# Kernel optimization log

Measured on AMD Instinct MI355X. Metric: run time of the kernel, lower is better.

## Reference

```python
"""Hybrid decoder trunk: DEPTH layers, each with parallel head groups (Hymba-style) of three causal token mixers fed by one combined input projection and merged by one output projection, followed by a squared-ReLU MLP.

Inputs: x (BATCH, SEQ, D_MODEL) float32 plus per-layer parameters stacked on a leading DEPTH axis.
Output: (BATCH, SEQ, D_MODEL).

Per layer:
  h = RMSNorm(x); z = h @ w_in, columns split into
    [q | k | v] for dilated sliding-window attention (6 heads, ALiBi),
    [a | gate] for the Conformer convolution module (GLU -> causal depthwise conv 31 -> LayerNorm -> swish),
    [gate | x] for the Griffin recurrent block (GeLU gate * RG-LRU(causal conv4(x))).
  x = x + concat(attn, conv, lru) @ w_out
  x = x + relu(RMSNorm(x) @ w_up)^2 @ w_down
Final RMSNorm.
"""
import jax, jax.numpy as jnp
from jax import lax
import numpy as np

D_MODEL = 1024
BATCH = 32
SEQ = 2048
DEPTH = 2

HEAD_DIM = D_MODEL // 16
ATTN_HEADS = 6
ATTN_WIDTH = ATTN_HEADS * HEAD_DIM
ATTN_PATTERNS = ((128, 1), (512, 4), (2048, 16))
HEADS_PER_PATTERN = ATTN_HEADS // len(ATTN_PATTERNS)
CONV_GROUPS = 4
CONV_WIDTH = CONV_GROUPS * HEAD_DIM
CONV_TAPS = 31
LRU_HEADS = 6
LRU_WIDTH = LRU_HEADS * HEAD_DIM
LRU_CONV_TAPS = 4
LRU_C = 8.0
MIX_WIDTH = ATTN_WIDTH + CONV_WIDTH + LRU_WIDTH
D_FF = 4 * D_MODEL
RMS_EPS = 1e-6
LN_EPS = 1e-5

Q0 = 0
K0 = Q0 + ATTN_WIDTH
V0 = K0 + ATTN_WIDTH
CA0 = V0 + ATTN_WIDTH
CG0 = CA0 + CONV_WIDTH
LG0 = CG0 + CONV_WIDTH
LX0 = LG0 + LRU_WIDTH
IN_COLS = LX0 + LRU_WIDTH


def rmsnorm(x, g):
    xf = x.astype(jnp.float32)
    y = xf * lax.rsqrt(jnp.mean(xf * xf, axis=-1, keepdims=True) + RMS_EPS)
    return y.astype(x.dtype) * g


def layernorm(x, g, b):
    xf = x.astype(jnp.float32)
    mu = jnp.mean(xf, axis=-1, keepdims=True)
    var = jnp.mean(jnp.square(xf - mu), axis=-1, keepdims=True)
    y = (xf - mu) * lax.rsqrt(var + LN_EPS)
    return y.astype(x.dtype) * g + b


def alibi_slopes(n):
    return jnp.asarray(2.0 ** (-8.0 * np.arange(1, n + 1) / n), dtype=jnp.float32)


def causal_depthwise_conv(x, w, b):
    K, C = w.shape
    y = lax.conv_general_dilated(x, w[:, None, :], window_strides=(1,), padding=[(K - 1, 0)],
                                 dimension_numbers=("NWC", "WIO", "NWC"), feature_group_count=C)
    return y + b


def dilated_window_attention(q, k, v, slopes, window, dilation):
    """Causal attention of query t to keys t, t-d, t-2d, ..., t-window (d = dilation).
    Positions are regrouped by residue mod d (strided gather); within each residue
    sub-sequence this is a band of window//d steps, evaluated on blocks of window//d
    queries against their own and the previous block of keys.
    q, k, v: (B, S, H, Dh); slopes: (H,). Returns out (B, S, H, Dh) f32, lse (B, S, H) f32."""
    B, S, H, Dh = q.shape
    W = window // dilation
    L = S // dilation
    nb = -(-L // W)
    Lp = nb * W

    def to_blocks(t):
        t = t.reshape(B, L, dilation, H, Dh).transpose(0, 2, 3, 1, 4)
        t = jnp.pad(t, ((0, 0), (0, 0), (0, 0), (0, Lp - L), (0, 0)))
        return t.reshape(B, dilation, H, nb, W, Dh)

    def with_prev(t):
        prev = jnp.pad(t, ((0, 0), (0, 0), (0, 0), (1, 0), (0, 0), (0, 0)))[:, :, :, :-1]
        return jnp.concatenate([prev, t], axis=4)

    qb = to_blocks(q)
    kb = with_prev(to_blocks(k))
    vb = with_prev(to_blocks(v))
    s = jnp.einsum("brhnqc,brhnkc->brhnqk", qb, kb).astype(jnp.float32) * (Dh ** -0.5)
    qi = jnp.arange(W)[:, None]
    kj = jnp.arange(2 * W)[None, :]
    dist = qi + W - kj
    band = (dist >= 0) & (dist <= W)
    has_prev = (jnp.arange(nb)[:, None, None] > 0) | (kj[None] >= W)
    valid = band[None] & has_prev
    bias = -slopes[:, None, None] * (dilation * dist).astype(jnp.float32)[None]
    s = jnp.where(valid[None, None, None], s + bias[None, None, :, None], -jnp.inf)
    m = jnp.max(s, axis=-1, keepdims=True)
    p = jnp.exp(s - m)
    l = jnp.sum(p, axis=-1, keepdims=True)
    o = jnp.einsum("brhnqk,brhnkc->brhnqc", p, vb.astype(jnp.float32)) / l
    lse = (m + jnp.log(l))[..., 0]
    o = o.reshape(B, dilation, H, Lp, Dh)[:, :, :, :L].transpose(0, 3, 1, 2, 4).reshape(B, S, H, Dh)
    lse = lse.reshape(B, dilation, H, Lp)[..., :L].transpose(0, 3, 1, 2).reshape(B, S, H)
    return o, lse


def attention_mixer(q, k, v):
    B, S = q.shape[:2]
    slopes = alibi_slopes(ATTN_HEADS)
    outs, lses = [], []
    for g, (window, dilation) in enumerate(ATTN_PATTERNS):
        sl = slice(g * HEADS_PER_PATTERN, (g + 1) * HEADS_PER_PATTERN)
        o, lse = dilated_window_attention(q[:, :, sl], k[:, :, sl], v[:, :, sl], slopes[sl], window, dilation)
        outs.append(o)
        lses.append(lse)
    o = jnp.stack(outs, axis=2)
    lse = jnp.stack(lses, axis=2)
    alpha = jax.nn.softmax(lse, axis=2)
    return (o * alpha[..., None]).reshape(B, S, ATTN_WIDTH).astype(q.dtype)


def conv_module(a, gate, dw_w, dw_b, ln_g, ln_b):
    u = a * jax.nn.sigmoid(gate)
    u = causal_depthwise_conv(u, dw_w, dw_b)
    u = layernorm(u, ln_g, ln_b)
    return jax.nn.silu(u)


def rg_lru(x, w_a, b_a, w_x, b_x, lam):
    B, S, C = x.shape
    xh = x.reshape(B, S, LRU_HEADS, C // LRU_HEADS)
    r = jax.nn.sigmoid(jnp.einsum("bshi,hio->bsho", xh, w_a).reshape(B, S, C) + b_a)
    i = jax.nn.sigmoid(jnp.einsum("bshi,hio->bsho", xh, w_x).reshape(B, S, C) + b_x)
    log_a = -LRU_C * r.astype(jnp.float32) * jax.nn.softplus(-lam.astype(jnp.float32))
    a = jnp.exp(log_a)
    b = jnp.sqrt(-jnp.expm1(2.0 * log_a)) * (i * x).astype(jnp.float32)

    def combine(left, right):
        a1, b1 = left
        a2, b2 = right
        return a1 * a2, a2 * b1 + b2

    _, h = lax.associative_scan(combine, (a, b), axis=1)
    return h.astype(x.dtype)


def recurrent_mixer(gate, xr, cw, cb, w_a, b_a, w_x, b_x, lam):
    u = causal_depthwise_conv(xr, cw, cb)
    return jax.nn.gelu(gate) * rg_lru(u, w_a, b_a, w_x, b_x, lam)


def hybrid_layer(x, norm1_g, w_in, conv_dw_w, conv_dw_b, conv_ln_g, conv_ln_b,
                 lru_conv_w, lru_conv_b, lru_wa, lru_ba, lru_wx, lru_bx, lru_lambda,
                 w_out, norm2_g, w_up, w_down):
    B, S, _ = x.shape
    h = rmsnorm(x, norm1_g)
    z = jnp.einsum("bsd,dc->bsc", h, w_in)
    q = z[..., Q0:K0].reshape(B, S, ATTN_HEADS, HEAD_DIM)
    k = z[..., K0:V0].reshape(B, S, ATTN_HEADS, HEAD_DIM)
    v = z[..., V0:CA0].reshape(B, S, ATTN_HEADS, HEAD_DIM)
    y_attn = attention_mixer(q, k, v)
    y_conv = conv_module(z[..., CA0:CG0], z[..., CG0:LG0], conv_dw_w, conv_dw_b, conv_ln_g, conv_ln_b)
    y_lru = recurrent_mixer(z[..., LG0:LX0], z[..., LX0:IN_COLS], lru_conv_w, lru_conv_b,
                            lru_wa, lru_ba, lru_wx, lru_bx, lru_lambda)
    mix = jnp.concatenate([y_attn, y_conv, y_lru], axis=-1)
    x = x + jnp.einsum("bsc,cd->bsd", mix, w_out)
    h2 = rmsnorm(x, norm2_g)
    ff = jnp.square(jax.nn.relu(jnp.einsum("bsd,df->bsf", h2, w_up)))
    return x + jnp.einsum("bsf,fd->bsd", ff, w_down)


def setup_inputs(seed: int = 0) -> dict:
    key = jax.random.key(seed)
    ks = jax.random.split(key, 20)
    n = jax.random.normal
    f32 = jnp.float32
    x = n(ks[0], (BATCH, SEQ, D_MODEL), f32)
    norm1_g = 1.0 + 0.02 * n(ks[1], (DEPTH, D_MODEL), f32)
    w_in = n(ks[2], (DEPTH, D_MODEL, IN_COLS), f32) * D_MODEL ** -0.5
    conv_dw_w = n(ks[3], (DEPTH, CONV_TAPS, CONV_WIDTH), f32) * CONV_TAPS ** -0.5
    conv_dw_b = 0.02 * n(ks[4], (DEPTH, CONV_WIDTH), f32)
    conv_ln_g = 1.0 + 0.02 * n(ks[5], (DEPTH, CONV_WIDTH), f32)
    conv_ln_b = 0.02 * n(ks[6], (DEPTH, CONV_WIDTH), f32)
    lru_conv_w = n(ks[7], (DEPTH, LRU_CONV_TAPS, LRU_WIDTH), f32) * LRU_CONV_TAPS ** -0.5
    lru_conv_b = 0.02 * n(ks[8], (DEPTH, LRU_WIDTH), f32)
    blk = LRU_WIDTH // LRU_HEADS
    lru_wa = n(ks[9], (DEPTH, LRU_HEADS, blk, blk), f32) * blk ** -0.5
    lru_ba = 0.02 * n(ks[10], (DEPTH, LRU_WIDTH), f32)
    lru_wx = n(ks[11], (DEPTH, LRU_HEADS, blk, blk), f32) * blk ** -0.5
    lru_bx = 0.02 * n(ks[12], (DEPTH, LRU_WIDTH), f32)
    a_c = jax.random.uniform(ks[13], (DEPTH, LRU_WIDTH), f32, 0.9, 0.999)
    a0 = a_c ** (1.0 / LRU_C)
    lru_lambda = jnp.log(a0) - jnp.log1p(-a0)
    w_out = n(ks[14], (DEPTH, MIX_WIDTH, D_MODEL), f32) * MIX_WIDTH ** -0.5
    norm2_g = 1.0 + 0.02 * n(ks[15], (DEPTH, D_MODEL), f32)
    w_up = n(ks[16], (DEPTH, D_MODEL, D_FF), f32) * D_MODEL ** -0.5
    w_down = n(ks[17], (DEPTH, D_FF, D_MODEL), f32) * D_FF ** -0.5
    final_g = 1.0 + 0.02 * n(ks[18], (D_MODEL,), f32)
    return {"x": x, "norm1_g": norm1_g, "w_in": w_in, "conv_dw_w": conv_dw_w, "conv_dw_b": conv_dw_b,
            "conv_ln_g": conv_ln_g, "conv_ln_b": conv_ln_b, "lru_conv_w": lru_conv_w, "lru_conv_b": lru_conv_b,
            "lru_wa": lru_wa, "lru_ba": lru_ba, "lru_wx": lru_wx, "lru_bx": lru_bx, "lru_lambda": lru_lambda,
            "w_out": w_out, "norm2_g": norm2_g, "w_up": w_up, "w_down": w_down, "final_g": final_g}


def reference(x, norm1_g, w_in, conv_dw_w, conv_dw_b, conv_ln_g, conv_ln_b, lru_conv_w, lru_conv_b,
              lru_wa, lru_ba, lru_wx, lru_bx, lru_lambda, w_out, norm2_g, w_up, w_down, final_g):
    for l in range(DEPTH):
        x = hybrid_layer(x, norm1_g[l], w_in[l], conv_dw_w[l], conv_dw_b[l], conv_ln_g[l], conv_ln_b[l],
                         lru_conv_w[l], lru_conv_b[l], lru_wa[l], lru_ba[l], lru_wx[l], lru_bx[l], lru_lambda[l],
                         w_out[l], norm2_g[l], w_up[l], w_down[l])
    return rmsnorm(x, final_g)
```

## Files before the change

### kernel.hip

```cpp
#include <hip/hip_runtime.h>
#include <hip/hip_cooperative_groups.h>
#include <cstdio>
#include <cstdint>
namespace cg = cooperative_groups;

#ifndef ONE_LAUNCH
#define ONE_LAUNCH 1
#endif

#define LAS __attribute__((address_space(3)))
typedef unsigned short bf16_t;
typedef short bf16x8 __attribute__((ext_vector_type(8)));
typedef float f32x4 __attribute__((ext_vector_type(4)));
typedef float f32x2 __attribute__((ext_vector_type(2)));
typedef unsigned u32x4 __attribute__((ext_vector_type(4)));
typedef unsigned u32x2 __attribute__((ext_vector_type(2)));
typedef short v4i16_t __attribute__((ext_vector_type(4)));
typedef unsigned long long u64;

constexpr int DM = 1024, BATCH = 32, SEQ = 2048, M = BATCH * SEQ;
constexpr int HD = 64, AW = 384, CW = 256, LW = 384, INC = 2432, INP = 2560, FF = 4096;
constexpr int Q0 = 0, K0 = 384, V0 = 768, CA0 = 1152, CG0 = 1408, LG0 = 1664, LX0 = 2048;
constexpr float RMS_EPS = 1e-6f, LN_EPS = 1e-5f;
constexpr float LOG2E = 1.4426950408889634f, LN2 = 0.6931471805599453f;

constexpr size_t MiB = 1u << 20;
constexpr size_t WS_CTR = 0, WS_BAR = 65536;
constexpr size_t WS_CTR_UNUSED = 0;
constexpr size_t WS_W = 2 * MiB, W_LAYER = 23 * MiB;
constexpr size_t WO_IN = 0, WO_OUT = 5 * MiB, WO_UP = 7 * MiB, WO_DN = 15 * MiB;
constexpr size_t WS_SSQ = 48 * MiB;
constexpr size_t WS_LSE = 51 * MiB;
constexpr size_t WS_XB = 53 * MiB;
constexpr size_t WS_BIG = 181 * MiB;
constexpr size_t WS_Z = WS_BIG, WS_MIX = WS_BIG + 304 * MiB, WS_AO = WS_BIG + 432 * MiB;
constexpr size_t WS_Y2 = WS_BIG + 480 * MiB, WS_SUM = WS_BIG + 528 * MiB;
constexpr size_t WS_WTG = 1 * MiB;
constexpr size_t WS_END = WS_BIG + 530 * MiB;
constexpr int N_LRUC = 6 * BATCH * 16, N_ATT = BATCH * 96;

constexpr int LDS_BYTES = 147456;
constexpr int MISC_OFF = 131072;

__device__ __forceinline__ float bf_lo(unsigned w) { return __uint_as_float(w << 16); }
__device__ __forceinline__ float bf_hi(unsigned w) { return __uint_as_float(w & 0xffff0000u); }
__device__ __forceinline__ float bf2f(bf16_t b) { return __uint_as_float((unsigned)b << 16); }
__device__ __forceinline__ unsigned f2bf(float f) { unsigned u = __float_as_uint(f); return (u + 0x7fffu + ((u >> 16) & 1u)) >> 16; }
__device__ __forceinline__ unsigned pk2(float lo, float hi) { return f2bf(lo) | (f2bf(hi) << 16); }
__device__ __forceinline__ unsigned cvt_pk_bf16(float lo, float hi) { unsigned r; asm volatile("v_cvt_pk_bf16_f32 %0, %1, %2" : "=v"(r) : "v"(lo), "v"(hi)); return r; }
__device__ __forceinline__ float sigmoidf_(float x) { return __builtin_amdgcn_rcpf(1.f + __expf(-x)); }
__device__ __forceinline__ float wave_sum(float v) {
#pragma unroll
    for (int o = 1; o < 64; o <<= 1) v += __shfl_xor(v, o);
    return v;
}
__device__ __forceinline__ float rinv_from(u64 v) { return rsqrtf((float)v * (1.0f / 16777216.0f) * (1.0f / 1024.0f) + RMS_EPS); }

namespace pg8 {
constexpr int BM = 256, BK = 64, HALF = 128, HTB = HALF * BK * 2, STAGE_BYTES = 8 * HTB, NXCD = 8, WGM = 8;
__host__ __device__ __forceinline__ int lds_byte(int r, int c) { const int st = (r >> 4) * 2 + (c >> 5), rr = r & 15, cc = c & 31, ob = rr * 64 + cc * 2; return st * 1024 + (ob ^ (((ob >> 9) & 1) << 5)); }
__host__ __device__ __forceinline__ void stage_rc(int b, int& R, int& C) { const int st = b / 1024, sb = b % 1024, swz = sb ^ (((sb >> 9) & 1) << 5); R = (st >> 1) * 16 + swz / 64; C = (st & 1) * 32 + (swz % 64) / 2; }
__host__ __device__ __forceinline__ int perm32(int rho) { const int n = rho >> 4, i = rho & 15; return 8 * (i >> 2) + 4 * n + (i & 3); }

struct Unit { int pm, pn; };
struct Gemm { const bf16_t* A; const bf16_t* Bt; int M, N, K; };

struct StaticOrder {
    int nM, nN, nwg, G, c;
    __host__ __device__ void init(int M_, int N_, int G_, int c_) { nM = M_ / BM; nN = N_ / BM; nwg = nM * nN; G = G_; c = c_; }
    __host__ __device__ bool next(int i, Unit& u) const {
        const long L = (long)i * G + c; if (L >= nwg) return false;
        int wgid = (int)L; { const int q = nwg / NXCD, r = nwg % NXCD, xcd = wgid % NXCD, off = wgid / NXCD; wgid = (xcd < r ? xcd * (q + 1) : r * (q + 1) + (xcd - r) * q) + off; }
        const int nig = WGM * nN, gid = wgid / nig, fm = gid * WGM, gsz = (nM - fm) < WGM ? (nM - fm) : WGM;
        u.pm = fm + ((wgid % nig) % gsz); u.pn = (wgid % nig) / gsz; return true;
    }
    __device__ __forceinline__ void a_ready(const Unit&) const {}
    __device__ __forceinline__ void done(const Unit&) const {}
};

template <int ACT> struct EpiRowScale {
    static constexpr bool PERM = true, AFTER_DRAIN = false;
    bf16_t* O; int ldc; const u64* ssq; int nvalid;
    __device__ __forceinline__ void operator()(const f32x4 (&acc)[2][2][4][2], const Unit& u, int wr, int wc, int fr, int fq) const {
        const int row0 = u.pm * BM + wr * 64 + fr; const int col0 = u.pn * BM + wc * 32 + 8 * fq;
        float rs[2][4];
        { const int ln = fr + 16 * fq; float rl[2];
#pragma unroll
          for (int ai = 0; ai < 2; ++ai) rl[ai] = rinv_from(ssq[u.pm * BM + ai * HALF + wr * 64 + ln]);
#pragma unroll
          for (int ai = 0; ai < 2; ++ai)
#pragma unroll
              for (int m = 0; m < 4; ++m) rs[ai][m] = __shfl(rl[ai], 16 * m + fr); }
        const bool two = (u.pn * BM + HALF < nvalid);
#pragma unroll
        for (int ai = 0; ai < 2; ++ai)
#pragma unroll
            for (int m = 0; m < 4; ++m) {
                const int row = row0 + ai * HALF + m * 16; const float s = rs[ai][m];
                bf16_t* rowp = O + (size_t)row * ldc + col0;
#pragma unroll
                for (int bj = 0; bj < 2; ++bj) {
                    if (bj == 0 || two) {
                        f32x4 v0 = acc[ai][bj][m][0] * s, v1 = acc[ai][bj][m][1] * s;
                        if (ACT == 1) {
#pragma unroll
                            for (int e = 0; e < 4; ++e) { float a = fmaxf(v0[e], 0.f), b = fmaxf(v1[e], 0.f); v0[e] = a * a; v1[e] = b * b; }
                        }
                        u32x4 w; w.x = cvt_pk_bf16(v0[0], v0[1]); w.y = cvt_pk_bf16(v0[2], v0[3]); w.z = cvt_pk_bf16(v1[0], v1[1]); w.w = cvt_pk_bf16(v1[2], v1[3]);
                        __builtin_nontemporal_store(w, (u32x4*)(rowp + bj * HALF));
                    }
                }
            }
    }
};
struct EpiResid {
    static constexpr bool PERM = true, AFTER_DRAIN = false;
    bf16_t* xb; u64* ssq;
    __device__ __forceinline__ void operator()(const f32x4 (&acc)[2][2][4][2], const Unit& u, int wr, int wc, int fr, int fq) const {
        const int col0 = u.pn * BM + wc * 32 + 8 * fq;
#pragma unroll
        for (int ai = 0; ai < 2; ++ai) {
            u32x4 bs[4][2]; float qs[4];
#pragma unroll
            for (int m = 0; m < 4; ++m) { const size_t off = (size_t)(u.pm * BM + ai * HALF + wr * 64 + m * 16 + fr) * DM + col0;
#pragma unroll
                for (int bj = 0; bj < 2; ++bj) bs[m][bj] = *(const u32x4*)(xb + off + bj * HALF); }
#pragma unroll
            for (int m = 0; m < 4; ++m) {
                const int row = u.pm * BM + ai * HALF + wr * 64 + m * 16 + fr; const size_t off = (size_t)row * DM + col0; float q = 0.f;
#pragma unroll
                for (int bj = 0; bj < 2; ++bj) {
                    const f32x4 a0 = acc[ai][bj][m][0], a1 = acc[ai][bj][m][1]; const u32x4 b4 = bs[m][bj];
                    const float o0 = bf_lo(b4.x) + a0[0], o1 = bf_hi(b4.x) + a0[1], o2 = bf_lo(b4.y) + a0[2], o3 = bf_hi(b4.y) + a0[3];
                    const float o4 = bf_lo(b4.z) + a1[0], o5 = bf_hi(b4.z) + a1[1], o6 = bf_lo(b4.w) + a1[2], o7 = bf_hi(b4.w) + a1[3];
                    q += ((o0 * o0 + o1 * o1) + (o2 * o2 + o3 * o3)) + ((o4 * o4 + o5 * o5) + (o6 * o6 + o7 * o7));
                    u32x4 w; w.x = cvt_pk_bf16(o0, o1); w.y = cvt_pk_bf16(o2, o3); w.z = cvt_pk_bf16(o4, o5); w.w = cvt_pk_bf16(o6, o7);
                    *(u32x4*)(xb + off + bj * HALF) = w;
                }
                q += __shfl_xor(q, 16); q += __shfl_xor(q, 32); qs[m] = q;
            }
            { const float mine = fq == 0 ? qs[0] : (fq == 1 ? qs[1] : (fq == 2 ? qs[2] : qs[3]));
              __hip_atomic_fetch_add(ssq + (u.pm * BM + ai * HALF + wr * 64 + 16 * fq + fr), (u64)(mine * 16777216.0f), __ATOMIC_RELAXED, __HIP_MEMORY_SCOPE_AGENT); }
            asm volatile("" ::: "memory");
        }
    }
};

template <class Epi, class Sched, bool ALIGN_EPI = false, bool SP2 = false>
__device__ __forceinline__ void gemm_phase(LAS unsigned char* lds, const Gemm g, const Sched& S, const Epi& E) {
    const int tid = threadIdx.x, wid = __builtin_amdgcn_readfirstlane(tid >> 6), lane = tid & 63, wr = wid >> 2, wc = wid & 3, fr = lane & 15, fq = lane >> 4;
    const int K = g.K, nt = K / BK;
    unsigned voffA[2], voffB[2];
#pragma unroll
    for (int i = 0; i < 2; ++i) { int R, C; stage_rc(tid * 16 + i * 8192, R, C); const int Rb = Epi::PERM ? ((R & ~31) + perm32(R & 31)) : R;
        voffA[i] = (unsigned)(R * K + C) * 2u; voffB[i] = (unsigned)(Rb * K + C) * 2u; }
    const size_t kstep = (size_t)(BK * 2);
    const size_t hstep = (size_t)HALF * K * 2;
    const size_t tstep = 2 * hstep;
    const unsigned ldsw = (unsigned)wid * 1024u;
    const int aoff = lds_byte(wr * 64 + fr, fq * 8), boff = lds_byte(wc * 32 + fr, fq * 8);
#define PG8_SA(b, h) (((b) * 2 + (h)) * HTB)
#define PG8_SB(b, h) ((4 + (b) * 2 + (h)) * HTB)
#define PG8_STAGE(bufoff, gbase, voff) do { _Pragma("unroll") for (int _i = 0; _i < 2; ++_i) \
        __builtin_amdgcn_global_load_lds((const unsigned*)((const char*)(gbase) + (voff)[_i]), (LAS unsigned*)(lds + (bufoff) + ldsw + _i * 8192), 16, 0, 0); } while (0)
#define PG8_LDA(dst, b, h) do { _Pragma("unroll") for (int m = 0; m < 4; ++m) _Pragma("unroll") for (int k = 0; k < 2; ++k) dst[m][k] = *(const LAS bf16x8*)(lds + PG8_SA(b, h) + aoff + m * 2048 + k * 1024); } while (0)
#define PG8_LDB(dst, b, h) do { _Pragma("unroll") for (int n = 0; n < 2; ++n) _Pragma("unroll") for (int k = 0; k < 2; ++k) dst[n][k] = *(const LAS bf16x8*)(lds + PG8_SB(b, h) + boff + n * 2048 + k * 1024); } while (0)
#define PG8_MMA(ai, bj, At, Bt) do { __builtin_amdgcn_s_setprio(1); _Pragma("unroll") for (int m = 0; m < 4; ++m) _Pragma("unroll") for (int n = 0; n < 2; ++n) _Pragma("unroll") for (int k = 0; k < 2; ++k) \
        acc[ai][bj][m][n] = __builtin_amdgcn_mfma_f32_16x16x32_bf16(Bt[n][k], At[m][k], acc[ai][bj][m][n], 0, 0, 0); __builtin_amdgcn_s_setprio(0); } while (0)
#define PG8_WAIT_V(n) asm volatile("s_waitcnt vmcnt(" #n ")" ::: "memory")
#define PG8_WAIT_L(n) asm volatile("s_waitcnt lgkmcnt(" #n ")" ::: "memory")
#define PG8_BAR __builtin_amdgcn_s_barrier()
#define PG8_SCHED __builtin_amdgcn_sched_barrier(0)
    Unit cur, nxt; int ui = 0;
    if (!S.next(0, cur)) return;
    f32x4 acc[2][2][4][2];
#pragma unroll
    for (int a = 0; a < 2; ++a)
#pragma unroll
        for (int b = 0; b < 2; ++b)
#pragma unroll
            for (int m = 0; m < 4; ++m)
#pragma unroll
                for (int n = 0; n < 2; ++n) acc[a][b][m][n] = (f32x4){0.f, 0.f, 0.f, 0.f};
    bf16x8 At[4][2], B0[2][2], B1[2][2];
    const char* cA = (const char*)g.A + (size_t)cur.pm * tstep; const char* cB = (const char*)g.Bt + (size_t)cur.pn * tstep;
    S.a_ready(cur);
    if constexpr (SP2) {
        PG8_STAGE(PG8_SB(0, 0), cB, voffB); PG8_STAGE(PG8_SB(0, 1), cB + hstep, voffB); PG8_STAGE(PG8_SA(0, 0), cA, voffA); PG8_STAGE(PG8_SA(0, 1), cA + hstep, voffA);
        if (wr == 1) PG8_BAR;
        PG8_WAIT_V(2); PG8_BAR;
        PG8_STAGE(PG8_SB(1, 0), cB + kstep, voffB); PG8_STAGE(PG8_SA(1, 0), cA + kstep, voffA); PG8_STAGE(PG8_SB(1, 1), cB + hstep + kstep, voffB);
        PG8_WAIT_V(6); PG8_BAR;
    } else {
        PG8_STAGE(PG8_SB(0, 0), cB, voffB); PG8_STAGE(PG8_SA(0, 0), cA, voffA); PG8_STAGE(PG8_SB(0, 1), cB + hstep, voffB); PG8_STAGE(PG8_SA(0, 1), cA + hstep, voffA);
        if (wr == 1) PG8_BAR;
        PG8_WAIT_V(4); PG8_BAR;
        PG8_STAGE(PG8_SB(1, 0), cB + kstep, voffB); PG8_STAGE(PG8_SA(1, 0), cA + kstep, voffA); PG8_STAGE(PG8_SB(1, 1), cB + hstep + kstep, voffB);
        PG8_WAIT_V(6); PG8_BAR;
    }
    for (;;) {
        const bool has_next = S.next(ui + 1, nxt);
        const char* nA = has_next ? (const char*)g.A + (size_t)nxt.pm * tstep : cA; const char* nB = has_next ? (const char*)g.Bt + (size_t)nxt.pn * tstep : cB;
        for (int t = 0; t < nt; t += 2) {
            const bool last = (t == nt - 2);
            const char* a1 = cA + (size_t)(t + 1) * kstep;
            const char* a2 = last ? nA : cA + (size_t)(t + 2) * kstep; const char* b2 = last ? nB : cB + (size_t)(t + 2) * kstep;
            const char* a3 = a2 + kstep; const char* b3 = b2 + kstep;
            if (last && has_next) S.a_ready(nxt);
            if constexpr (SP2) {
            PG8_LDB(B0, 0, 0); PG8_LDB(B1, 0, 1); PG8_SCHED; PG8_LDA(At, 0, 0); PG8_STAGE(PG8_SA(1, 1), a1 + hstep, voffA);
            PG8_WAIT_V(8); PG8_WAIT_L(0); PG8_BAR; PG8_MMA(0, 0, At, B0); PG8_MMA(0, 1, At, B1); PG8_BAR; PG8_SCHED;
            PG8_LDA(At, 0, 1); PG8_STAGE(PG8_SB(0, 0), b2, voffB); PG8_STAGE(PG8_SB(0, 1), b2 + hstep, voffB); PG8_STAGE(PG8_SA(0, 0), a2, voffA);
            PG8_WAIT_V(8); PG8_WAIT_L(0); PG8_BAR; PG8_MMA(1, 0, At, B0); PG8_MMA(1, 1, At, B1); PG8_BAR; PG8_SCHED;
            PG8_LDB(B0, 1, 0); PG8_LDB(B1, 1, 1); PG8_SCHED; PG8_LDA(At, 1, 0); PG8_STAGE(PG8_SA(0, 1), a2 + hstep, voffA);
            PG8_WAIT_V(8); PG8_WAIT_L(0); PG8_BAR; PG8_MMA(0, 0, At, B0); PG8_MMA(0, 1, At, B1); PG8_BAR; PG8_SCHED;
            PG8_LDA(At, 1, 1); PG8_STAGE(PG8_SB(1, 0), b3, voffB); PG8_STAGE(PG8_SB(1, 1), b3 + hstep, voffB); PG8_STAGE(PG8_SA(1, 0), a3, voffA);
            PG8_WAIT_V(8); PG8_WAIT_L(0); PG8_BAR; PG8_MMA(1, 0, At, B0); PG8_MMA(1, 1, At, B1); PG8_BAR; PG8_SCHED;
            } else {
            PG8_LDB(B0, 0, 0); PG8_SCHED; PG8_LDA(At, 0, 0); PG8_STAGE(PG8_SA(1, 1), a1 + hstep, voffA);
            PG8_WAIT_L(8); PG8_BAR; PG8_WAIT_L(0); PG8_MMA(0, 0, At, B0); PG8_BAR; PG8_SCHED;
// ... 35 lines not shown
#undef PG8_STAGE
#undef PG8_LDA
#undef PG8_LDB
#undef PG8_MMA
#undef PG8_WAIT_V
#undef PG8_WAIT_L
#undef PG8_BAR
#undef PG8_SCHED
}
}

typedef __attribute__((address_space(1))) unsigned char gchar_t;
__device__ __forceinline__ unsigned char* launder(unsigned char* p) { size_t z = 0; asm volatile("" : "+s"(z)); return p + z; }
__device__ __forceinline__ const float* gptr(const float* p) { return (const float*)(const __attribute__((address_space(1))) float*)p; }
__device__ __forceinline__ int launder_v(int x) { asm volatile("" : "+v"(x)); return x; }

#define XB_TMO      128
#define XB_XCNT(j)  (256  + 64 * (j))
#define XB_XSUB(j)  (1280 + 64 * (j))
#define XB_XGEN(j)  (2304 + 64 * (j))
#define XB_TOP      3328
#define XB_TOPGEN   3392
#define XCD_BAR_WORDS 3456
#define XB_SPIN_CAP (1u << 18)
__device__ __forceinline__ unsigned xb_ld(unsigned* p)              { return __hip_atomic_load(p, __ATOMIC_RELAXED, __HIP_MEMORY_SCOPE_AGENT); }
__device__ __forceinline__ unsigned xb_add(unsigned* p, unsigned v) { return __hip_atomic_fetch_add(p, v, __ATOMIC_RELAXED, __HIP_MEMORY_SCOPE_AGENT); }
__device__ __forceinline__ unsigned xb_xcc_id() { return (unsigned)__builtin_amdgcn_s_getreg((3 << 11) | 20) & 0xFu; }
#define XB_SPIN(cond, bar) do { unsigned _sp = 0; while (cond) { __builtin_amdgcn_s_sleep(1); \
    if ((++_sp & 255u) == 0u) { if (xb_ld(&(bar)[XB_TMO])) break; if (_sp > XB_SPIN_CAP) { atomicAdd(&(bar)[XB_TMO], 1u); break; } } } } while (0)
struct XcdBarrier { unsigned* bar; unsigned x; volatile LAS unsigned* st; };
__device__ __forceinline__ XcdBarrier xcd_barrier_post(unsigned* bar, volatile LAS unsigned* st) {
    XcdBarrier b; b.bar = bar; b.x = xb_xcc_id(); b.st = st;
    if (threadIdx.x == 0) (void)xb_add(&bar[XB_XCNT(b.x)], 1u);
    return b;
}
__device__ __forceinline__ void xcd_barrier_complete(unsigned* bar, unsigned x, unsigned& nloc, unsigned& nx) {
    const unsigned G = gridDim.x * gridDim.y * gridDim.z;
    unsigned sum, cnt, mine, sp = 0u;
    for (;;) {
        sum = 0u; cnt = 0u; mine = 0u;
#pragma unroll
        for (unsigned j = 0; j < 16; ++j) { const unsigned c = xb_ld(&bar[XB_XCNT(j)]); sum += c; cnt += (c > 0u) ? 1u : 0u; mine = (j == x) ? c : mine; }
        if (sum == G) break;
        __builtin_amdgcn_s_sleep(1);
        if ((++sp & 255u) == 0u) { if (xb_ld(&bar[XB_TMO])) break; if (sp > XB_SPIN_CAP) { atomicAdd(&bar[XB_TMO], 1u); break; } }
    }
    nloc = mine > 0u ? mine : 1u; nx = cnt > 0u ? cnt : 1u;
}
__device__ __forceinline__ void xcd_barrier(const XcdBarrier& b) {
    asm volatile("s_waitcnt vmcnt(0)" ::: "memory");
    __syncthreads();
    if (threadIdx.x == 0) {
        unsigned* bar = b.bar;
        __builtin_amdgcn_s_waitcnt(0);
        unsigned nloc = b.st[0], nx = b.st[1];
        if (nloc == 0u) { xcd_barrier_complete(bar, b.x, nloc, nx); b.st[0] = nloc; b.st[1] = nx; }
        const unsigned old = xb_add(&bar[XB_XSUB(b.x)], 1u);
        const unsigned gen = old / nloc;
        if (old + 1u == (gen + 1u) * nloc) {
            __builtin_amdgcn_fence(__ATOMIC_RELEASE, "agent");
            asm volatile("s_waitcnt vmcnt(0)" ::: "memory");
            const unsigned og = xb_add(&bar[XB_TOP], 1u);
            const unsigned tg = og / nx;
            if (og + 1u == (tg + 1u) * nx) xb_add(&bar[XB_TOPGEN], 1u);
            else XB_SPIN(xb_ld(&bar[XB_TOPGEN]) == tg, bar);
            __builtin_amdgcn_fence(__ATOMIC_ACQUIRE, "agent");
            xb_add(&bar[XB_XGEN(b.x)], 1u);
            asm volatile("s_waitcnt vmcnt(0)" ::: "memory");
        } else {
            XB_SPIN(xb_ld(&bar[XB_XGEN(b.x)]) == gen, bar);
            __builtin_amdgcn_fence(__ATOMIC_ACQUIRE, "agent");
            asm volatile("s_waitcnt vmcnt(0)" ::: "memory");
        }
    }
    __syncthreads();
}
struct Args { const float* in[19]; float* out; unsigned char* ws; int ph_lo, ph_hi; };

struct Ctx {
    const float* const* in; float* out; unsigned char* ws;
    LAS unsigned char* lds; int tid, lane, wave, G, bid;
};

__device__ __forceinline__ void tr_item(const float* W, int K, int N, bf16_t* WT, const float* gs, LAS float* scr, int item, int lane) {
    const int nblk = N / 32, kb = item / nblk, nb = item % nblk, k0 = 64 * kb, n0 = 32 * nb;
    const int c4 = (lane & 7) * 4;
#pragma unroll
    for (int i = 0; i < 8; ++i) { const int kk = 8 * i + (lane >> 3); const float s = gs ? gs[k0 + kk] : 1.f; const f32x4 v = *(const f32x4*)(W + (size_t)(k0 + kk) * N + n0 + c4) * s;
        LAS float* d = scr + kk * 33 + c4; d[0] = v[0]; d[1] = v[1]; d[2] = v[2]; d[3] = v[3]; }
    asm volatile("s_waitcnt lgkmcnt(0)" ::: "memory");
    const int c = lane & 7;
#pragma unroll
    for (int j = 0; j < 4; ++j) { const int n = (lane >> 3) + 8 * j; const LAS float* s = scr + (8 * c) * 33 + n;
        u32x4 o; o.x = pk2(s[0 * 33], s[1 * 33]); o.y = pk2(s[2 * 33], s[3 * 33]); o.z = pk2(s[4 * 33], s[5 * 33]); o.w = pk2(s[6 * 33], s[7 * 33]);
        *(u32x4*)(WT + (size_t)(n0 + n) * K + k0 + 8 * c) = o; }
    asm volatile("s_waitcnt lgkmcnt(0)" ::: "memory");
}

__device__ __forceinline__ void prologue(const Ctx& C) {
    const int gw = C.bid * 8 + C.wave, NGW = C.G * 8; const int gt = C.bid * 512 + C.tid, NGT = C.G * 512;
    { u64* s = (u64*)(C.ws + WS_SSQ) + M; for (int i = gt; i < 4 * M; i += NGT) s[i] = 0ull;
      unsigned* ctr = (unsigned*)(C.ws + WS_CTR); if (gt < 64) ctr[gt] = 0u;
      unsigned* barw = (unsigned*)(C.ws + WS_BAR); if (gt < 3456) barw[gt] = 0u;
      for (int l = 0; l < 2; ++l) { u32x4* p = (u32x4*)((bf16_t*)(C.ws + WS_W + l * W_LAYER + WO_IN) + (size_t)INC * DM); for (int i = gt; i < (INP - INC) * DM / 8; i += NGT) p[i] = (u32x4){0u, 0u, 0u, 0u}; } }
    { bf16_t* wtg = (bf16_t*)(C.ws + WS_WTG);
      for (int i = gt; i < 2 * 6 * 2 * 4096; i += NGT) { const int o = i & 63, k = (i >> 6) & 63, mat = (i >> 12) & 1, lh = i >> 13;
          const float v = (mat ? gptr(C.in[11]) : gptr(C.in[9]))[(size_t)lh * 4096 + k * 64 + o]; wtg[((size_t)(lh * 2 + mat) * 64 + o) * 64 + k] = (bf16_t)f2bf(v); } }
    LAS float* scr = (LAS float*)(C.lds + C.wave * 16384);
    constexpr int I_IN = (DM / 64) * (INC / 32), I_OUT = (DM / 64) * (DM / 32), I_UP = (DM / 64) * (FF / 32), I_DN = (FF / 64) * (DM / 32), I_L = I_IN + I_OUT + I_UP + I_DN;
    for (int it = gw; it < 2 * I_L; it += NGW) {
        const int l = it / I_L; int r = it % I_L; unsigned char* wb = C.ws + WS_W + l * W_LAYER;
        if (r < I_IN) { tr_item(gptr(C.in[2]) + (size_t)l * DM * INC, DM, INC, (bf16_t*)(wb + WO_IN), gptr(C.in[1]) + l * DM, scr, r, C.lane); continue; } r -= I_IN;
        if (r < I_OUT) { tr_item(gptr(C.in[14]) + (size_t)l * DM * DM, DM, DM, (bf16_t*)(wb + WO_OUT), nullptr, scr, r, C.lane); continue; } r -= I_OUT;
        if (r < I_UP) { tr_item(gptr(C.in[16]) + (size_t)l * DM * FF, DM, FF, (bf16_t*)(wb + WO_UP), gptr(C.in[15]) + l * DM, scr, r, C.lane); continue; } r -= I_UP;
        tr_item(gptr(C.in[17]) + (size_t)l * FF * DM, FF, DM, (bf16_t*)(wb + WO_DN), nullptr, scr, r, C.lane);
    }
    const float* x = gptr(C.in[0]); bf16_t* xb = (bf16_t*)(C.ws + WS_XB); u64* ssq0 = (u64*)(C.ws + WS_SSQ);
    for (int m0 = gw * 4; m0 < M; m0 += NGW * 4) {
        f32x4 v[4][4]; float sq[4];
#pragma unroll
        for (int r = 0; r < 4; ++r) { const f32x4* xr = (const f32x4*)(x + (size_t)(m0 + r) * DM) + 2 * C.lane;
#pragma unroll
            for (int j = 0; j < 2; ++j) { v[r][2 * j] = xr[128 * j]; v[r][2 * j + 1] = xr[128 * j + 1]; } }
#pragma unroll
        for (int r = 0; r < 4; ++r) { float s = 0.f;
#pragma unroll
            for (int j = 0; j < 4; ++j) s += (v[r][j].x * v[r][j].x + v[r][j].y * v[r][j].y) + (v[r][j].z * v[r][j].z + v[r][j].w * v[r][j].w);
            sq[r] = wave_sum(s); }
#pragma unroll
        for (int r = 0; r < 4; ++r) {
            if (C.lane == 0) ssq0[m0 + r] = (u64)(sq[r] * 16777216.0f);
            u32x4* o16 = (u32x4*)(xb + (size_t)(m0 + r) * DM) + C.lane;
#pragma unroll
            for (int j = 0; j < 2; ++j) { u32x4 w; w.x = pk2(v[r][2 * j].x, v[r][2 * j].y); w.y = pk2(v[r][2 * j].z, v[r][2 * j].w); w.z = pk2(v[r][2 * j + 1].x, v[r][2 * j + 1].y); w.w = pk2(v[r][2 * j + 1].z, v[r][2 * j + 1].w); o16[64 * j] = w; } }
    }
}

struct MixCtx { const bf16_t* Z; bf16_t* MIX; bf16_t* AO; float* LSE; bf16_t* Y2; float* SUM; const bf16_t* WTG; const float* const* in; int l; };
__device__ __forceinline__ MixCtx mk_mix(unsigned char* ws, const float* const* in, int l) { ws = launder(ws); asm volatile("" : "+s"(l));
    MixCtx X; X.Z = (const bf16_t*)(ws + WS_Z); X.MIX = (bf16_t*)(ws + WS_MIX); X.AO = (bf16_t*)(ws + WS_AO); X.LSE = (float*)(ws + WS_LSE); X.Y2 = (bf16_t*)(ws + WS_Y2); X.SUM = (float*)(ws + WS_SUM); X.WTG = (const bf16_t*)(ws + WS_WTG); X.in = in; X.l = l; return X; }

struct AttnPre { u32x4 k[4], v[4]; bf16x8 q0, q1; };
__device__ __forceinline__ void attn_load(const bf16_t* Z, int a, int tid, AttnPre& P) {
    const int lane = tid & 63, w = tid >> 6;
    const int b = a / 96, rem = a % 96, h = rem >> 4, u16 = rem & 15;
    const int sh = 2 * (h >> 1), dil = 1 << sh, nbm = (16 >> sh) - 1;
    const int r = u16 >> (4 - sh), n = u16 & nbm;
    const bf16_t* zb = Z + (size_t)b * SEQ * INC;
#pragma unroll
    for (int i = 0; i < 4; ++i) { const int c = tid + 512 * i; const int row = c >> 3, ch = c & 7; const int sub = (n - 1) * 128 + row;
        P.k[i] = (u32x4){0u, 0u, 0u, 0u}; P.v[i] = (u32x4){0u, 0u, 0u, 0u};
        if (sub >= 0) { const size_t off = (size_t)(sub * dil + r) * INC + h * 64 + ch * 8; P.k[i] = *(const u32x4*)(zb + off + K0); P.v[i] = *(const u32x4*)(zb + off + V0); } }
    const int j = lane & 15, kq = lane >> 4; const int qi = 16 * w + j; const int qpos = (n * 128 + qi) * dil + r;
    const bf16_t* qp = zb + (size_t)qpos * INC + Q0 + h * 64 + kq * 8;
    P.q0 = *(const bf16x8*)qp; P.q1 = *(const bf16x8*)(qp + 32);
}
__device__ __forceinline__ void attn_compute(const MixCtx& X, int a, LAS unsigned char* lds, int tid, const bf16x8 q0, const bf16x8 q1) {
    const int lane = tid & 63, w = __builtin_amdgcn_readfirstlane(tid >> 6);
    const int b = a / 96, rem = a % 96, h = rem >> 4, u16 = rem & 15;
    const int sh = 2 * (h >> 1), dil = 1 << sh, nbm = (16 >> sh) - 1;
    const int r = u16 >> (4 - sh), n = u16 & nbm;
    const float slope = exp2f(-8.0f * (float)(h + 1) / 6.0f);
    const float c1 = 0.125f * LOG2E, c2 = slope * (float)dil * LOG2E;
    LAS unsigned char* Kl = lds; LAS unsigned char* Vl = lds + 39168;
    const int j = lane & 15, kq = lane >> 4;
    const int qi = 16 * w + j; const int qpos = (n * 128 + qi) * dil + r;
    float s[9][4]; float mx = -1e30f;
    const int d0 = j + 128 - 4 * kq;
    float be[4]; const float bstep = 16.0f * c2;
#pragma unroll
    for (int e = 0; e < 4; ++e) be[e] = -c2 * (float)(d0 - e);
    const int nlive0 = (n == 0) ? (8 - w) : 0;
#pragma unroll
    for (int tt = 0; tt < 9; ++tt) {
        if (tt >= nlive0) {
            const int kt = w + tt; const LAS unsigned char* p = Kl + (16 * kt + j) * 144 + kq * 16;
            const bf16x8 k0f = *(const LAS bf16x8*)p, k1f = *(const LAS bf16x8*)(p + 64);
            f32x4 acc = (f32x4){0.f, 0.f, 0.f, 0.f};
            acc = __builtin_amdgcn_mfma_f32_16x16x32_bf16(k0f, q0, acc, 0, 0, 0);
            acc = __builtin_amdgcn_mfma_f32_16x16x32_bf16(k1f, q1, acc, 0, 0, 0);
#pragma unroll
            for (int e = 0; e < 4; ++e) {
                float v = acc[e] * c1 + (be[e] + bstep * (float)tt);
                if (tt == 0) { if (d0 - e > 128) v = -1e30f; }
                if (tt == 8) { if (d0 - 128 - e < 0) v = -1e30f; }
                s[tt][e] = v; mx = fmaxf(mx, v); }
        } else {
// ... 210 lines not shown
            SA[w * 64 + lane] = aa; SB[w * 64 + lane] = hh;
            __syncthreads();
            float hin = CAR[(chunk & 1) * 64 + lane];
            for (int sgi = 0; sgi < w; ++sgi) hin = SA[sgi * 64 + lane] * hin + SB[sgi * 64 + lane];
            hh = hin;
#pragma unroll
            for (int i = 0; i < 16; i += 2) { hh = av[i] * hh + bv[i]; const float h0 = hh; hh = av[i + 1] * hh + bv[i + 1]; const int tl = 16 * w + i;
                const float g0 = gelu_tanh(bf2f(*(const LAS bf16_t*)(GT + tl * 144 + lane * 2))), g1 = gelu_tanh(bf2f(*(const LAS bf16_t*)(GT + (tl + 1) * 144 + lane * 2)));
                const unsigned pk = cvt_pk_bf16(g0 * h0, g1 * hh);
                *(LAS bf16_t*)(OT + tl * 144 + lane * 2) = (bf16_t)(pk & 0xffffu); *(LAS bf16_t*)(OT + (tl + 1) * 144 + lane * 2) = (bf16_t)(pk >> 16); }
            if (w == 7) CAR[((chunk + 1) & 1) * 64 + lane] = hh;
            __syncthreads();
        }
#pragma unroll
        for (int i = 0; i < 2; ++i) { const int idx = tid + 512 * i; const int row = idx >> 3, ch = idx & 7;
            *(u32x4*)(X.MIX + ((size_t)b * SEQ + 15 * 128 + row) * DM + AW + CW + c0 + ch * 8) = *(const LAS u32x4*)(OT + row * 144 + ch * 16); }
    }
}

__device__ __forceinline__ void mixer_phase(const Ctx& C, int l) {
    lru_chain(C.ws, C.in, l, C.lds, C.tid, C.bid, C.G);
    int a_start, a_cnt, a_stride;
    if (C.G == 256) { if (C.bid >= 192) { a_start = (C.bid - 192) * 27; a_cnt = 27; } else { a_start = 64 * 27 + C.bid * 7; a_cnt = 7; } a_stride = 1; }
    else { a_start = C.bid; a_stride = C.G; a_cnt = (N_ATT - C.bid + C.G - 1) / C.G; }
    attn_loop(C.ws, C.in, l, C.lds, C.tid, a_start, a_cnt, a_stride);
    conv_loop(C.ws, C.in, l, C.lds, C.tid, C.bid, C.G);
}

__device__ __forceinline__ void alpha_phase(const Ctx& C) {
    const bf16_t* AO = (const bf16_t*)(C.ws + WS_AO); bf16_t* MIX = (bf16_t*)(C.ws + WS_MIX); const float* LSE = (const float*)(C.ws + WS_LSE);
    const int gw = C.bid * 8 + C.wave, NGW = C.G * 8;
    for (int tg = gw; tg < M / 4; tg += NGW) {
#pragma unroll
        for (int i = 0; i < 3; ++i) { const int L = C.lane + 64 * i; const size_t tok = (size_t)4 * tg + L / 48; const int ch = L % 48, h = ch >> 3, jj = h & 1, g = h >> 1;
            const float l0 = LSE[tok * 6 + jj], l1 = LSE[tok * 6 + 2 + jj], l2 = LSE[tok * 6 + 4 + jj];
            const float mx = fmaxf(l0, fmaxf(l1, l2)); const float e0 = __expf(l0 - mx), e1 = __expf(l1 - mx), e2 = __expf(l2 - mx);
            const float al = (g == 0 ? e0 : (g == 1 ? e1 : e2)) / (e0 + e1 + e2);
            const u32x4 v = *(const u32x4*)(AO + tok * AW + ch * 8); u32x4 o;
            o.x = pk2(bf_lo(v.x) * al, bf_hi(v.x) * al); o.y = pk2(bf_lo(v.y) * al, bf_hi(v.y) * al); o.z = pk2(bf_lo(v.z) * al, bf_hi(v.z) * al); o.w = pk2(bf_lo(v.w) * al, bf_hi(v.w) * al);
            *(u32x4*)(MIX + tok * DM + ch * 8) = o; }
    }
}

__device__ __forceinline__ void final_phase(const Ctx& C) {
    const u64* ssq = (const u64*)(C.ws + WS_SSQ) + 4 * (size_t)M; const float* g = gptr(C.in[18]);
    const int gw = C.bid * 8 + C.wave, NGW = C.G * 8;
    f32x4 gv[4];
#pragma unroll
    for (int j = 0; j < 2; ++j) { gv[2 * j] = *((const f32x4*)g + 2 * C.lane + 128 * j); gv[2 * j + 1] = *((const f32x4*)g + 2 * C.lane + 128 * j + 1); }
    const bf16_t* XB = (const bf16_t*)(C.ws + WS_XB);
    for (int m0 = gw * 4; m0 < M; m0 += NGW * 4) {
        u32x4 v[4][2]; float ri[4];
#pragma unroll
        for (int r = 0; r < 4; ++r) { ri[r] = rinv_from(__hip_atomic_load(ssq + m0 + r, __ATOMIC_RELAXED, __HIP_MEMORY_SCOPE_AGENT)); const u32x4* xi = (const u32x4*)(XB + (size_t)(m0 + r) * DM) + C.lane;
#pragma unroll
            for (int j = 0; j < 2; ++j) v[r][j] = xi[64 * j]; }
#pragma unroll
        for (int r = 0; r < 4; ++r) { f32x4* xr = (f32x4*)(C.out + (size_t)(m0 + r) * DM) + 2 * C.lane;
#pragma unroll
            for (int j = 0; j < 2; ++j) { const u32x4 q = v[r][j];
                xr[128 * j] = (f32x4){bf_lo(q.x), bf_hi(q.x), bf_lo(q.y), bf_hi(q.y)} * ri[r] * gv[2 * j];
                xr[128 * j + 1] = (f32x4){bf_lo(q.z), bf_hi(q.z), bf_lo(q.w), bf_hi(q.w)} * ri[r] * gv[2 * j + 1]; } }
    }
}

constexpr int N_PHASES = 14;
__global__ void __launch_bounds__(512, 2) fwd_kernel(Args args) {
    extern __shared__ __attribute__((aligned(16))) unsigned char lds_raw[];
#define IN(k) (true)
#define MKCTX Ctx C; C.in = args.in; C.out = (float*)launder((unsigned char*)args.out); C.ws = launder(args.ws); C.lds = (LAS unsigned char*)lds_raw; \
    C.tid = launder_v((int)threadIdx.x); C.lane = C.tid & 63; C.wave = __builtin_amdgcn_readfirstlane(C.tid >> 6); C.G = gridDim.x; C.bid = blockIdx.x;
    LAS unsigned char* const ldsp = (LAS unsigned char*)lds_raw; const int G_ = gridDim.x, bid_ = blockIdx.x;
#define SYNC(k) do { xcd_barrier(xbar); } while (0)
    { volatile LAS unsigned* misc = (volatile LAS unsigned*)(lds_raw + MISC_OFF); if (threadIdx.x < 16) misc[threadIdx.x] = 0u; __syncthreads(); }
    if (IN(0)) { MKCTX; prologue(C); }
    cg::this_grid().sync();
    XcdBarrier xbar = xcd_barrier_post((unsigned*)(args.ws + WS_BAR), (volatile LAS unsigned*)((LAS unsigned char*)lds_raw + MISC_OFF + 32));
    for (int l = 0; l < 2; ++l) {
        asm volatile("" : "+s"(l));
        const int pb = 1 + 6 * l;
        if (IN(pb)) {
            unsigned char* ws = launder(args.ws); unsigned char* wb = ws + WS_W + l * W_LAYER;
            pg8::Gemm g{(const bf16_t*)(ws + WS_XB), (const bf16_t*)(wb + WO_IN), M, INP, DM}; pg8::StaticOrder S; S.init(M, INP, G_, bid_);
            pg8::EpiRowScale<0> E{(bf16_t*)(ws + WS_Z), INC, (const u64*)(ws + WS_SSQ) + (size_t)(2 * l) * M, INC};
            pg8::gemm_phase<pg8::EpiRowScale<0>, pg8::StaticOrder, true, true>(ldsp, g, S, E);
        }
        SYNC(pb);
        if (IN(pb + 1)) { MKCTX; mixer_phase(C, l); }
        SYNC(pb + 1);
        if (IN(pb + 2)) { MKCTX; alpha_phase(C); }
        SYNC(pb + 2);
        if (IN(pb + 3)) {
            unsigned char* ws = launder(args.ws); unsigned char* wb = ws + WS_W + l * W_LAYER;
            pg8::Gemm g{(const bf16_t*)(ws + WS_MIX), (const bf16_t*)(wb + WO_OUT), M, DM, DM}; pg8::StaticOrder S; S.init(M, DM, G_, bid_);
            pg8::EpiResid E{(bf16_t*)(ws + WS_XB), (u64*)(ws + WS_SSQ) + (size_t)(2 * l + 1) * M};
            pg8::gemm_phase<pg8::EpiResid, pg8::StaticOrder, true, true>(ldsp, g, S, E);
        }
        SYNC(pb + 3);
        if (IN(pb + 4)) {
            unsigned char* ws = launder(args.ws); unsigned char* wb = ws + WS_W + l * W_LAYER;
            pg8::Gemm g{(const bf16_t*)(ws + WS_XB), (const bf16_t*)(wb + WO_UP), M, FF, DM}; pg8::StaticOrder S; S.init(M, FF, G_, bid_);
            pg8::EpiRowScale<1> E{(bf16_t*)(ws + WS_BIG), FF, (const u64*)(ws + WS_SSQ) + (size_t)(2 * l + 1) * M, FF};
            pg8::gemm_phase<pg8::EpiRowScale<1>, pg8::StaticOrder, true, true>(ldsp, g, S, E);
        }
        SYNC(pb + 4);
        if (IN(pb + 5)) {
            unsigned char* ws = launder(args.ws); unsigned char* wb = ws + WS_W + l * W_LAYER;
            pg8::Gemm g{(const bf16_t*)(ws + WS_BIG), (const bf16_t*)(wb + WO_DN), M, DM, FF}; pg8::StaticOrder S; S.init(M, DM, G_, bid_);
            pg8::EpiResid E{(bf16_t*)(ws + WS_XB), (u64*)(ws + WS_SSQ) + (size_t)(2 * l + 2) * M};
            pg8::gemm_phase<pg8::EpiResid, pg8::StaticOrder, true, true>(ldsp, g, S, E);
        }
        SYNC(pb + 5);
    }
    if (IN(13)) { MKCTX; final_phase(C); }
#undef IN
#undef SYNC
#undef MKCTX
}

extern "C" void kernel_launch(void* const* d_in, const int* in_sizes, int n_in, void* d_out, int out_size, void* d_ws, size_t ws_size, hipStream_t stream) {
    static int grid = 0;
    if (grid == 0) {
        if (n_in != 19 || in_sizes[0] != M * DM || out_size != M * DM || ws_size < WS_END) { fprintf(stderr, "kernel_launch: unexpected shapes (n_in %d, in0 %d, out %d, ws %zu)\n", n_in, n_in > 0 ? in_sizes[0] : -1, out_size, ws_size); grid = -1; return; }
        int dev = 0, cus = 0, per_cu = 0;
        if (hipGetDevice(&dev) != hipSuccess || hipDeviceGetAttribute(&cus, hipDeviceAttributeMultiprocessorCount, dev) != hipSuccess) { grid = -1; return; }
        if (hipFuncSetAttribute((const void*)fwd_kernel, hipFuncAttributeMaxDynamicSharedMemorySize, LDS_BYTES) != hipSuccess) { fprintf(stderr, "kernel_launch: hipFuncSetAttribute failed\n"); grid = -1; return; }
        if (hipOccupancyMaxActiveBlocksPerMultiprocessor(&per_cu, (const void*)fwd_kernel, 512, LDS_BYTES) != hipSuccess || per_cu < 1) { fprintf(stderr, "kernel_launch: occupancy query says %d\n", per_cu); per_cu = 1; }
        (void)hipGetLastError();
        grid = cus * per_cu;
    }
    if (grid < 0) return;
    Args a{};
    for (int i = 0; i < 19; ++i) a.in[i] = (const float*)d_in[i];
    a.out = (float*)d_out; a.ws = (unsigned char*)d_ws;
#if ONE_LAUNCH
    a.ph_lo = 0; a.ph_hi = N_PHASES;
    void* kargs[] = {&a};
    hipError_t e = hipLaunchCooperativeKernel((const void*)fwd_kernel, dim3(grid), dim3(512), kargs, LDS_BYTES, stream);
    if (e != hipSuccess) fprintf(stderr, "cooperative launch failed: %s (grid %d)\n", hipGetErrorString(e), grid);
#else
    for (int p = 0; p < N_PHASES; ++p) { a.ph_lo = p; a.ph_hi = p + 1; hipLaunchKernelGGL(fwd_kernel, dim3(grid), dim3(512), LDS_BYTES, stream, a); }
#endif
}
```

Before: 3.493 ms.

## Permute weight rows so each wave owns contiguous 64-column output slabs, stage epilogue via LDS

Transposed weight rows are reordered with a bit permutation so that each wave's accumulator columns map to a contiguous 64-column block of the output instead of two strided 32-column halves. The row-scale epilogue now writes bf16 results into a per-wave LDS staging slice and rereads them so each lane issues full 128-byte-row-contiguous global stores. The residual epilogue is adjusted to the new column mapping. This aims to improve global store coalescing, at the cost of more LDS (which may reduce occupancy at 2 blocks/CU) and extra LDS traffic.

```diff
diff --git a/kernel.hip b/kernel.hip
--- a/kernel.hip
+++ b/kernel.hip
@@ -39,7 +39,8 @@
 constexpr size_t WS_END = WS_BIG + 530 * MiB;
 constexpr int N_LRUC = 6 * BATCH * 16, N_ATT = BATCH * 96;
 
-constexpr int LDS_BYTES = 147456;
+constexpr int LDS_BYTES = 151552;
+constexpr int EPI_STG_OFF = 131072 + 1024, EPI_STG_SLICE = 2304;
 constexpr int MISC_OFF = 131072;
 
 __device__ __forceinline__ float bf_lo(unsigned w) { return __uint_as_float(w << 16); }
@@ -80,36 +81,34 @@
 
 template <int ACT> struct EpiRowScale {
     static constexpr bool PERM = true, AFTER_DRAIN = false;
-    bf16_t* O; int ldc; const u64* ssq; int nvalid;
+    bf16_t* O; int ldc; const u64* ssq; int nvalid; LAS unsigned char* stg;
     __device__ __forceinline__ void operator()(const f32x4 (&acc)[2][2][4][2], const Unit& u, int wr, int wc, int fr, int fq) const {
-        const int row0 = u.pm * BM + wr * 64 + fr; const int col0 = u.pn * BM + wc * 32 + 8 * fq;
-        float rs[2][4];
-        { const int ln = fr + 16 * fq; float rl[2];
-#pragma unroll
-          for (int ai = 0; ai < 2; ++ai) rl[ai] = rinv_from(ssq[u.pm * BM + ai * HALF + wr * 64 + ln]);
-#pragma unroll
-          for (int ai = 0; ai < 2; ++ai)
-#pragma unroll
-              for (int m = 0; m < 4; ++m) rs[ai][m] = __shfl(rl[ai], 16 * m + fr); }
-        const bool two = (u.pn * BM + HALF < nvalid);
+        const int ln = fr + 16 * fq; const int colw = u.pn * BM + 64 * wc;
+        if (colw >= nvalid) return;
+        float rl[2];
+#pragma unroll
+        for (int ai = 0; ai < 2; ++ai) rl[ai] = rinv_from(ssq[u.pm * BM + ai * HALF + wr * 64 + ln]);
+        LAS unsigned char* sl = stg + (wr * 4 + wc) * EPI_STG_SLICE;
+        const int rr = ln >> 3, cc = ln & 7;
 #pragma unroll
         for (int ai = 0; ai < 2; ++ai)
 #pragma unroll
             for (int m = 0; m < 4; ++m) {
-                const int row = row0 + ai * HALF + m * 16; const float s = rs[ai][m];
-                bf16_t* rowp = O + (size_t)row * ldc + col0;
+                const float sc = __shfl(rl[ai], 16 * m + fr);
 #pragma unroll
                 for (int bj = 0; bj < 2; ++bj) {
-                    if (bj == 0 || two) {
-                        f32x4 v0 = acc[ai][bj][m][0] * s, v1 = acc[ai][bj][m][1] * s;
-                        if (ACT == 1) {
-#pragma unroll
-                            for (int e = 0; e < 4; ++e) { float a = fmaxf(v0[e], 0.f), b = fmaxf(v1[e], 0.f); v0[e] = a * a; v1[e] = b * b; }
-                        }
-                        u32x4 w; w.x = cvt_pk_bf16(v0[0], v0[1]); w.y = cvt_pk_bf16(v0[2], v0[3]); w.z = cvt_pk_bf16(v1[0], v1[1]); w.w = cvt_pk_bf16(v1[2], v1[3]);
-                        __builtin_nontemporal_store(w, (u32x4*)(rowp + bj * HALF));
+                    f32x4 v0 = acc[ai][bj][m][0] * sc, v1 = acc[ai][bj][m][1] * sc;
+                    if (ACT == 1) {
+#pragma unroll
+                        for (int e = 0; e < 4; ++e) { float a = fmaxf(v0[e], 0.f), b = fmaxf(v1[e], 0.f); v0[e] = a * a; v1[e] = b * b; }
                     }
+                    u32x4 w; w.x = cvt_pk_bf16(v0[0], v0[1]); w.y = cvt_pk_bf16(v0[2], v0[3]); w.z = cvt_pk_bf16(v1[0], v1[1]); w.w = cvt_pk_bf16(v1[2], v1[3]);
+                    *(LAS u32x4*)(sl + fr * 144 + bj * 64 + fq * 16) = w;
                 }
+                const int rowb = u.pm * BM + ai * HALF + wr * 64 + m * 16;
+#pragma unroll
+                for (int i = 0; i < 2; ++i) { const int r = rr + 8 * i; const u32x4 q = *(const LAS u32x4*)(sl + r * 144 + cc * 16);
+                    __builtin_nontemporal_store(q, (u32x4*)(O + (size_t)(rowb + r) * ldc + colw + cc * 8)); }
             }
     }
 };
@@ -117,14 +116,14 @@
     static constexpr bool PERM = true, AFTER_DRAIN = false;
     bf16_t* xb; u64* ssq;
     __device__ __forceinline__ void operator()(const f32x4 (&acc)[2][2][4][2], const Unit& u, int wr, int wc, int fr, int fq) const {
-        const int col0 = u.pn * BM + wc * 32 + 8 * fq;
+        const int col0 = u.pn * BM + wc * 64 + 8 * fq;
 #pragma unroll
         for (int ai = 0; ai < 2; ++ai) {
             u32x4 bs[4][2]; float qs[4];
 #pragma unroll
             for (int m = 0; m < 4; ++m) { const size_t off = (size_t)(u.pm * BM + ai * HALF + wr * 64 + m * 16 + fr) * DM + col0;
 #pragma unroll
-                for (int bj = 0; bj < 2; ++bj) bs[m][bj] = *(const u32x4*)(xb + off + bj * HALF); }
+                for (int bj = 0; bj < 2; ++bj) bs[m][bj] = *(const u32x4*)(xb + off + bj * 32); }
 #pragma unroll
             for (int m = 0; m < 4; ++m) {
                 const int row = u.pm * BM + ai * HALF + wr * 64 + m * 16 + fr; const size_t off = (size_t)row * DM + col0; float q = 0.f;
@@ -135,7 +134,7 @@
                     const float o4 = bf_lo(b4.z) + a1[0], o5 = bf_hi(b4.z) + a1[1], o6 = bf_lo(b4.w) + a1[2], o7 = bf_hi(b4.w) + a1[3];
                     q += ((o0 * o0 + o1 * o1) + (o2 * o2 + o3 * o3)) + ((o4 * o4 + o5 * o5) + (o6 * o6 + o7 * o7));
                     u32x4 w; w.x = cvt_pk_bf16(o0, o1); w.y = cvt_pk_bf16(o2, o3); w.z = cvt_pk_bf16(o4, o5); w.w = cvt_pk_bf16(o6, o7);
-                    *(u32x4*)(xb + off + bj * HALF) = w;
+                    *(u32x4*)(xb + off + bj * 32) = w;
                 }
                 q += __shfl_xor(q, 16); q += __shfl_xor(q, 32); qs[m] = q;
             }
@@ -337,6 +336,7 @@
     LAS unsigned char* lds; int tid, lane, wave, G, bid;
 };
 
+__host__ __device__ __forceinline__ int wrow(int n) { return (n & ~255) | (((n >> 5) & 1) << 7) | (((n >> 6) & 3) << 5) | (n & 31); }
 __device__ __forceinline__ void tr_item(const float* W, int K, int N, bf16_t* WT, const float* gs, LAS float* scr, int item, int lane) {
     const int nblk = N / 32, kb = item / nblk, nb = item % nblk, k0 = 64 * kb, n0 = 32 * nb;
     const int c4 = (lane & 7) * 4;
@@ -348,7 +348,7 @@
 #pragma unroll
     for (int j = 0; j < 4; ++j) { const int n = (lane >> 3) + 8 * j; const LAS float* s = scr + (8 * c) * 33 + n;
         u32x4 o; o.x = pk2(s[0 * 33], s[1 * 33]); o.y = pk2(s[2 * 33], s[3 * 33]); o.z = pk2(s[4 * 33], s[5 * 33]); o.w = pk2(s[6 * 33], s[7 * 33]);
-        *(u32x4*)(WT + (size_t)(n0 + n) * K + k0 + 8 * c) = o; }
+        *(u32x4*)(WT + (size_t)wrow(n0 + n) * K + k0 + 8 * c) = o; }
     asm volatile("s_waitcnt lgkmcnt(0)" ::: "memory");
 }
 
@@ -357,7 +357,7 @@
     { u64* s = (u64*)(C.ws + WS_SSQ) + M; for (int i = gt; i < 4 * M; i += NGT) s[i] = 0ull;
       unsigned* ctr = (unsigned*)(C.ws + WS_CTR); if (gt < 64) ctr[gt] = 0u;
       unsigned* barw = (unsigned*)(C.ws + WS_BAR); if (gt < 3456) barw[gt] = 0u;
-      for (int l = 0; l < 2; ++l) { u32x4* p = (u32x4*)((bf16_t*)(C.ws + WS_W + l * W_LAYER + WO_IN) + (size_t)INC * DM); for (int i = gt; i < (INP - INC) * DM / 8; i += NGT) p[i] = (u32x4){0u, 0u, 0u, 0u}; } }
+      for (int l = 0; l < 2; ++l) { bf16_t* wt = (bf16_t*)(C.ws + WS_W + l * W_LAYER + WO_IN); for (int i = gt; i < (INP - INC) * DM / 8; i += NGT) { const int n = INC + i / (DM / 8), ch = i % (DM / 8); *(u32x4*)(wt + (size_t)wrow(n) * DM + ch * 8) = (u32x4){0u, 0u, 0u, 0u}; } } }
     { bf16_t* wtg = (bf16_t*)(C.ws + WS_WTG);
       for (int i = gt; i < 2 * 6 * 2 * 4096; i += NGT) { const int o = i & 63, k = (i >> 6) & 63, mat = (i >> 12) & 1, lh = i >> 13;
           const float v = (mat ? gptr(C.in[11]) : gptr(C.in[9]))[(size_t)lh * 4096 + k * 64 + o]; wtg[((size_t)(lh * 2 + mat) * 64 + o) * 64 + k] = (bf16_t)f2bf(v); } }
@@ -734,7 +734,7 @@
         if (IN(pb)) {
             unsigned char* ws = launder(args.ws); unsigned char* wb = ws + WS_W + l * W_LAYER;
             pg8::Gemm g{(const bf16_t*)(ws + WS_XB), (const bf16_t*)(wb + WO_IN), M, INP, DM}; pg8::StaticOrder S; S.init(M, INP, G_, bid_);
-            pg8::EpiRowScale<0> E{(bf16_t*)(ws + WS_Z), INC, (const u64*)(ws + WS_SSQ) + (size_t)(2 * l) * M, INC};
+            pg8::EpiRowScale<0> E{(bf16_t*)(ws + WS_Z), INC, (const u64*)(ws + WS_SSQ) + (size_t)(2 * l) * M, INC, ldsp + EPI_STG_OFF};
             pg8::gemm_phase<pg8::EpiRowScale<0>, pg8::StaticOrder, true, true>(ldsp, g, S, E);
         }
         SYNC(pb);
@@ -752,7 +752,7 @@
         if (IN(pb + 4)) {
             unsigned char* ws = launder(args.ws); unsigned char* wb = ws + WS_W + l * W_LAYER;
             pg8::Gemm g{(const bf16_t*)(ws + WS_XB), (const bf16_t*)(wb + WO_UP), M, FF, DM}; pg8::StaticOrder S; S.init(M, FF, G_, bid_);
-            pg8::EpiRowScale<1> E{(bf16_t*)(ws + WS_BIG), FF, (const u64*)(ws + WS_SSQ) + (size_t)(2 * l + 1) * M, FF};
+            pg8::EpiRowScale<1> E{(bf16_t*)(ws + WS_BIG), FF, (const u64*)(ws + WS_SSQ) + (size_t)(2 * l + 1) * M, FF, ldsp + EPI_STG_OFF};
             pg8::gemm_phase<pg8::EpiRowScale<1>, pg8::StaticOrder, true, true>(ldsp, g, S, E);
         }
         SYNC(pb + 4);
```

New measurement: 3.358 ms. -3.9%, faster.
